# Performance work log

Hardware: AMD Instinct MI355X
Metric: run time of the kernel (lower is better)

Reference implementation:

```python
"""Hybrid autoregressive decoder trunk, two layers: interleaved + parallel token mixing with a macaron SwiGLU channel mixer.

Layer pattern: even layers use dilated sliding-window attention (ALiBi) and multi-head latent attention as parallel head groups. These share one combined input projection and one output projection, and their outputs are concatenated. Odd layers use stick-breaking attention. Every layer is [0.5*SwiGLU] -> [token mixer] -> [0.5*SwiGLU], each sub-layer pre-RMSNormed, with plain residual adds. The trunk ends with one final RMSNorm.

Input x: (BATCH, SEQ, D_MODEL) float32. Output: (BATCH, SEQ, D_MODEL).
"""
import jax, jax.numpy as jnp
from jax import lax

D_MODEL = 1024
BATCH = 16
SEQ = 2048
DEPTH = 2

N_EVEN = (DEPTH + 1) // 2
N_ODD = DEPTH // 2
D_FF = 2816
NORM_EPS = 1e-6
BLOCK = 128

A_HEADS = 8
A_HEAD_DIM = 64
A_BRANCHES = ((128, 1), (512, 4), (2048, 16))
B_HEADS = 8
B_NOPE_DIM = 64
B_ROPE_DIM = 32
B_V_DIM = 64
B_Q_RANK = 256
B_KV_RANK = 128
ROPE_THETA = 10000.0
A_QKV = 3 * A_HEADS * A_HEAD_DIM
AB_IN = A_QKV + B_Q_RANK + B_KV_RANK + B_ROPE_DIM
AB_OUT = A_HEADS * A_HEAD_DIM + B_HEADS * B_V_DIM
C_HEADS = 16
C_HEAD_DIM = 64
C_IN = 3 * C_HEADS * C_HEAD_DIM
C_OUT = C_HEADS * C_HEAD_DIM


def rmsnorm(x, g):
    xf = x.astype(jnp.float32)
    y = xf * lax.rsqrt(jnp.mean(xf * xf, axis=-1, keepdims=True) + NORM_EPS)
    return (y * g.astype(jnp.float32)).astype(x.dtype)


def swiglu(x, w_gate, w_up, w_down):
    return (jax.nn.silu(x @ w_gate) * (x @ w_up)) @ w_down


def rope(x):
    s, dr = x.shape[1], x.shape[-1]
    inv = ROPE_THETA ** (-jnp.arange(0, dr, 2, dtype=jnp.float32) / dr)
    ang = jnp.arange(s, dtype=jnp.float32)[:, None] * inv[None, :]
    cos = jnp.cos(ang)[None, :, None, :]
    sin = jnp.sin(ang)[None, :, None, :]
    xf = x.astype(jnp.float32)
    x1, x2 = xf[..., : dr // 2], xf[..., dr // 2:]
    return jnp.concatenate([x1 * cos - x2 * sin, x1 * sin + x2 * cos], axis=-1).astype(x.dtype)


def dilated_branch(q, k, v, window, dilation, slopes):
    '''One (window, dilation) branch. Query t attends to keys t, t-d, ..., t-(window/d)*d (>= 0).
    Keys are gathered by stride: the sequence is split into d residue-class subsequences, and each query attends
    within its subsequence over a causal band of window/d + 1 entries (current + previous 128-block).
    q, k, v: (b, s, h, dh). Returns normalised output (b, s, h, dh) f32, row max m and row sum l (b, s, h) f32.'''
    b, s, h, dh = q.shape
    n_back = window // dilation
    L = s // dilation
    nb = -(-L // BLOCK)
    Lp = nb * BLOCK

    def to_sub(t):
        t = t.reshape(b, L, dilation, h, dh)
        t = jnp.pad(t, ((0, 0), (0, Lp - L), (0, 0), (0, 0), (0, 0)))
        return t.reshape(b, nb, BLOCK, dilation, h, dh)

    def band(t):
        prev = jnp.pad(t, ((0, 0), (1, 0), (0, 0), (0, 0), (0, 0), (0, 0)))[:, :-1]
        return jnp.concatenate([prev, t], axis=2)

    qs = to_sub(q)
    kb = band(to_sub(k))
    vb = band(to_sub(v)).astype(jnp.float32)
    sc = jnp.einsum('bnqrhd,bnkrhd->bnrhqk', qs, kb, preferred_element_type=jnp.float32) * dh ** -0.5
    qi = jnp.arange(BLOCK)[:, None]
    kk = jnp.arange(2 * BLOCK)[None, :]
    rel = qi + BLOCK - kk
    j_abs = jnp.arange(nb)[:, None, None] * BLOCK - BLOCK + kk[None]
    valid = (rel >= 0)[None] & (rel <= n_back)[None] & (j_abs >= 0)
    bias = -slopes[:, None, None] * (rel * dilation).astype(jnp.float32)[None]
    sc = jnp.where(valid[None, :, None, None], sc + bias[None, None, None], -jnp.inf)
    m = jnp.max(sc, axis=-1)
    p = jnp.exp(sc - m[..., None])
    l = jnp.sum(p, axis=-1)
    o = jnp.einsum('bnrhqk,bnkrhd->bnqrhd', p, vb)
    m = jnp.moveaxis(m, -1, 2)
    l = jnp.moveaxis(l, -1, 2)
    o = o / l[..., None]
    o = o.reshape(b, Lp, dilation, h, dh)[:, :L].reshape(b, s, h, dh)
    m = m.reshape(b, Lp, dilation, h)[:, :L].reshape(b, s, h)
    l = l.reshape(b, Lp, dilation, h)[:, :L].reshape(b, s, h)
    return o, m, l


def dilated_attention(q, k, v):
    '''LongNet mixture of dilations. The branch outputs are combined with weights proportional to their softmax denominators.'''
    slopes = 2.0 ** (-8.0 * jnp.arange(1, A_HEADS + 1, dtype=jnp.float32) / A_HEADS)
    outs = [dilated_branch(q, k, v, w, d, slopes) for (w, d) in A_BRANCHES]
    o_all = jnp.stack([o for o, _, _ in outs])
    m_all = jnp.stack([m for _, m, _ in outs])
    l_all = jnp.stack([l for _, _, l in outs])
    den = l_all * jnp.exp(m_all - jnp.max(m_all, axis=0, keepdims=True))
    alpha = den / jnp.sum(den, axis=0, keepdims=True)
    return jnp.sum(alpha[..., None] * o_all, axis=0)


def to_blocks(t):
    b, s = t.shape[0], t.shape[1]
    return jnp.moveaxis(t.reshape((b, s // BLOCK, BLOCK) + t.shape[2:]), 1, 0)


def from_blocks(t):
    t = jnp.moveaxis(t, 0, 1)
    return t.reshape((t.shape[0], t.shape[1] * t.shape[2]) + t.shape[3:])


def mla_attention(qn, qr, kn, kr, v):
    '''Causal softmax attention of MLA. The score is q_nope.k_nope + q_rope.k_rope, with k_rope shared by all heads.
    qn, kn: (b, s, h, 64); qr: (b, s, h, 32); kr: (b, s, 32); v: (b, s, h, 64).'''
    s = qn.shape[1]
    scale = (B_NOPE_DIM + B_ROPE_DIM) ** -0.5
    kpos = jnp.arange(s)
    vf = v.astype(jnp.float32)

    def one(args):
        qn_b, qr_b, idx = args
        sc = (jnp.einsum('bqhd,bkhd->bhqk', qn_b, kn, preferred_element_type=jnp.float32)
              + jnp.einsum('bqhd,bkd->bhqk', qr_b, kr, preferred_element_type=jnp.float32)) * scale
        qpos = idx * BLOCK + jnp.arange(BLOCK)
        sc = jnp.where(kpos[None, :] <= qpos[:, None], sc, -jnp.inf)
        p = jax.nn.softmax(sc, axis=-1)
        return jnp.einsum('bhqk,bkhd->bqhd', p, vf)

    out = lax.map(one, (to_blocks(qn), to_blocks(qr), jnp.arange(s // BLOCK)))
    return from_blocks(out)


def stick_breaking_attention(q, k, v):
    '''Strictly causal stick-breaking attention with beta = sigmoid(q.k/sqrt(d)).
    A[t,s] = beta[t,s] * prod_{s<j<t} (1 - beta[t,j]), computed in log space with a reverse cumulative sum.
    q, k, v: (b, s, h, dh).'''
    s, dh = q.shape[1], q.shape[-1]
    kpos = jnp.arange(s)
    vf = v.astype(jnp.float32)

    def one(args):
        q_b, idx = args
        z = jnp.einsum('bqhd,bkhd->bhqk', q_b, k, preferred_element_type=jnp.float32) * dh ** -0.5
        qpos = idx * BLOCK + jnp.arange(BLOCK)
        strict = kpos[None, :] < qpos[:, None]
        log1m = jnp.where(strict, -jax.nn.softplus(z), 0.0)
        later = lax.cumsum(log1m, axis=3, reverse=True) - log1m
        a = jnp.where(strict, jnp.exp(jax.nn.log_sigmoid(z) + later), 0.0)
        return jnp.einsum('bhqk,bkhd->bqhd', a, vf)

    out = lax.map(one, (to_blocks(q), jnp.arange(s // BLOCK)))
    return from_blocks(out)


def mixer_ab(h, w_in, q_norm_g, w_uq, kv_norm_g, w_ukv, w_out):
    '''Even-layer mixer. One combined input projection is split into A heads and B heads; their outputs are concatenated and passed through one output projection.'''
    b, s, _ = h.shape
    proj = h @ w_in
    a_qkv = proj[..., :A_QKV].reshape(b, s, 3, A_HEADS, A_HEAD_DIM)
    c_q = proj[..., A_QKV:A_QKV + B_Q_RANK]
    c_kv = proj[..., A_QKV + B_Q_RANK:A_QKV + B_Q_RANK + B_KV_RANK]
    k_rope = proj[..., A_QKV + B_Q_RANK + B_KV_RANK:]
    o_a = dilated_attention(a_qkv[:, :, 0], a_qkv[:, :, 1], a_qkv[:, :, 2])
    q = (rmsnorm(c_q, q_norm_g) @ w_uq).reshape(b, s, B_HEADS, B_NOPE_DIM + B_ROPE_DIM)
    kv = (rmsnorm(c_kv, kv_norm_g) @ w_ukv).reshape(b, s, B_HEADS, B_NOPE_DIM + B_V_DIM)
    qn, qr = q[..., :B_NOPE_DIM], rope(q[..., B_NOPE_DIM:])
    kn, vb = kv[..., :B_NOPE_DIM], kv[..., B_NOPE_DIM:]
    kr = rope(k_rope[:, :, None, :])[:, :, 0]
    o_b = mla_attention(qn, qr, kn, kr, vb)
    o = jnp.concatenate([o_a.reshape(b, s, A_HEADS * A_HEAD_DIM),
                         o_b.reshape(b, s, B_HEADS * B_V_DIM)], axis=-1).astype(h.dtype)
    return o @ w_out


def mixer_c(h, w_in, w_out):
    b, s, _ = h.shape
    qkv = (h @ w_in).reshape(b, s, 3, C_HEADS, C_HEAD_DIM)
    o = stick_breaking_attention(qkv[:, :, 0], qkv[:, :, 1], qkv[:, :, 2])
    return o.reshape(b, s, C_OUT).astype(h.dtype) @ w_out


def setup_inputs(seed: int = 0) -> dict:
    key = jax.random.key(seed)
    ks = jax.random.split(key, 16)
    f32 = jnp.float32

    def nrm(k, shape, fan_in):
        return jax.random.normal(k, shape, f32) * fan_in ** -0.5

    def gain(k, shape):
        return 1.0 + 0.02 * jax.random.normal(k, shape, f32)

    return {
        'x': jax.random.normal(ks[0], (BATCH, SEQ, D_MODEL), f32),
        'ffn_norm_g': gain(ks[1], (DEPTH, 2, D_MODEL)),
        'mix_norm_g': gain(ks[2], (DEPTH, D_MODEL)),
        'ffn_w_gate': nrm(ks[3], (DEPTH, 2, D_MODEL, D_FF), D_MODEL),
        'ffn_w_up': nrm(ks[4], (DEPTH, 2, D_MODEL, D_FF), D_MODEL),
        'ffn_w_down': nrm(ks[5], (DEPTH, 2, D_FF, D_MODEL), D_FF),
        'ab_w_in': nrm(ks[6], (N_EVEN, D_MODEL, AB_IN), D_MODEL),
        'mla_q_norm_g': gain(ks[7], (N_EVEN, B_Q_RANK)),
        'mla_w_uq': nrm(ks[8], (N_EVEN, B_Q_RANK, B_HEADS * (B_NOPE_DIM + B_ROPE_DIM)), B_Q_RANK),
        'mla_kv_norm_g': gain(ks[9], (N_EVEN, B_KV_RANK)),
        'mla_w_ukv': nrm(ks[10], (N_EVEN, B_KV_RANK, B_HEADS * (B_NOPE_DIM + B_V_DIM)), B_KV_RANK),
        'ab_w_out': nrm(ks[11], (N_EVEN, AB_OUT, D_MODEL), AB_OUT),
        'sb_w_in': nrm(ks[12], (N_ODD, D_MODEL, C_IN), D_MODEL),
        'sb_w_out': nrm(ks[13], (N_ODD, C_OUT, D_MODEL), C_OUT),
        'final_norm_g': gain(ks[14], (D_MODEL,)),
    }


def reference(x, ffn_norm_g, mix_norm_g, ffn_w_gate, ffn_w_up, ffn_w_down, ab_w_in, mla_q_norm_g,
              mla_w_uq, mla_kv_norm_g, mla_w_ukv, ab_w_out, sb_w_in, sb_w_out, final_norm_g):
    for i in range(DEPTH):
        x = x + 0.5 * swiglu(rmsnorm(x, ffn_norm_g[i, 0]), ffn_w_gate[i, 0], ffn_w_up[i, 0], ffn_w_down[i, 0])
        h = rmsnorm(x, mix_norm_g[i])
        if i % 2 == 0:
            e = i // 2
            x = x + mixer_ab(h, ab_w_in[e], mla_q_norm_g[e], mla_w_uq[e], mla_kv_norm_g[e], mla_w_ukv[e], ab_w_out[e])
        else:
            o = i // 2
            x = x + mixer_c(h, sb_w_in[o], sb_w_out[o])
        x = x + 0.5 * swiglu(rmsnorm(x, ffn_norm_g[i, 1]), ffn_w_gate[i, 1], ffn_w_up[i, 1], ffn_w_down[i, 1])
    return rmsnorm(x, final_norm_g)
```

## Files before the change

### kernel.hip

```cpp
#include <hip/hip_runtime.h>
#include <hip/hip_cooperative_groups.h>
#include <cstdio>
#include <cstdint>
namespace cg = cooperative_groups;

__device__ __forceinline__ int opaque_tid() { int t = threadIdx.x; asm volatile("" : "+v"(t)); return t; }
namespace pg8 {
#define PG8_LAS __attribute__((address_space(3)))
typedef unsigned short bf16_t;
typedef short bf16x8 __attribute__((ext_vector_type(8)));
typedef float f32x4 __attribute__((ext_vector_type(4)));
typedef unsigned u32x4 __attribute__((ext_vector_type(4)));
constexpr int BM = 256, BK = 64, HALF = 128, HTB = HALF * BK * 2  , STAGE_BYTES = 8 * HTB, NXCD = 8, WGM = 8;

__host__ __device__ __forceinline__ int lds_byte(int r, int c) { const int st = (r >> 4) * 2 + (c >> 5), rr = r & 15, cc = c & 31, ob = rr * 64 + cc * 2; return st * 1024 + (ob ^ (((ob >> 9) & 1) << 5)); }
__host__ __device__ __forceinline__ void stage_rc(int b, int& R, int& C) { const int st = b / 1024, sb = b % 1024, swz = sb ^ (((sb >> 9) & 1) << 5); R = (st >> 1) * 16 + swz / 64; C = (st & 1) * 32 + (swz % 64) / 2; }
__host__ __device__ __forceinline__ int perm32(int rho) { const int n = rho >> 4, i = rho & 15; return 8 * (i >> 2) + 4 * n + (i & 3); }

struct Unit { int pm, pn; };
struct Gemm { const bf16_t* A; const bf16_t* Bt; int M, N, K; };

struct StaticOrder {
    int nM, nN, nwg, G, c;
    __host__ __device__ void init(int M, int N, int G_, int c_) { nM = M / BM; nN = N / BM; nwg = nM * nN; G = G_; c = c_; }
// ... 652 lines not shown
        float suf = carry; \
        _Pragma("unroll") for (int g = 3; g >= 0; --g) { \
            const float T = suf * (hi == 0 ? og[g] : 1.f); const int b = 4 * g; \
            const float l3 = T, l2 = l3 * om[b + 3], l1 = l2 * om[b + 2], l0 = l1 * om[b + 1]; \
            p[b + 3] *= l3; p[b + 2] *= l2; p[b + 1] *= l1; p[b] *= l0; \
            suf *= gs[g] * og[g]; } \
        carry = suf; \
        bf16x8 pf[2]; pf[0] = packp(p, 0); pf[1] = packp(p, 8); \
        asm volatile("s_waitcnt lgkmcnt(0)" ::: "memory"); \
        pv_tile<32>(o, (lds_cptr)wl, pf, lane); } while (0)
    bf16x8 kfA[4], kfB[4], kfC[4]; u32x4 vrA[4], vrB[4], vrC[4];
    int j = (q0 + 30) >> 5;
#define SBW_CL(x) ((x) < 0 ? 0 : (x))
    SBW_LOAD(j, kfA, vrA);
    SBW_LOAD(SBW_CL(j - 1), kfB, vrB);
    for (;;) {
        SBW_LOAD(SBW_CL(j - 2), kfC, vrC);
        SBW_TILE(j, kfA, vrA);
        if (j < 1 || !__any(carry > 0.f)) break;
        SBW_LOAD(SBW_CL(j - 3), kfA, vrA);
        SBW_TILE(j - 1, kfB, vrB);
        if (j < 2 || !__any(carry > 0.f)) break;
        SBW_LOAD(SBW_CL(j - 4), kfB, vrB);
        SBW_TILE(j - 2, kfC, vrC);
        if (j < 3 || !__any(carry > 0.f)) break;
        j -= 3;
    }
#undef SBW_CL
#undef SBW_LOAD
#undef SBW_TILE
    asm volatile("s_waitcnt lgkmcnt(0)" ::: "memory");
    store_o(o, 1.0f, O + (size_t)qpos * ldo, hi);
}

__device__ __forceinline__ void dil_unit(const bf16_t* QKV, float* scr, bf16_t* O, int b, int h, int blk, char* shm) {
    const int tid = opaque_tid(), lane = tid & 63, r32 = lane & 31, hi = lane >> 5; const int wid = __builtin_amdgcn_readfirstlane(tid >> 6);
    const int T0 = blk * 512; const size_t rb = (size_t)b * 2048;
    const bf16_t* Qh = QKV + h * 64; const bf16_t* Kh = QKV + 512 + h * 64; const bf16_t* Vh = QKV + 1024 + h * 64;
    const float sc = 0.125f * kLog2e, slope2 = __builtin_amdgcn_exp2f(-(float)(h + 1)) * kLog2e;
    char* wl = shm + wid * 4096;
    float* sO = scr; float* sM = scr + 512 * 64; float* sL = sM + 512;
#pragma unroll 1
    for (int br = 0; br < 3; ++br) {
        const int lg = 2 * br, d = 1 << lg;
        const float sl = slope2 * (float)d;
#pragma unroll 1
        for (int rep = 0; rep < 2; ++rep) {
            const int k = wid + 8 * rep, res = k & (d - 1), c = k >> lg, tq0 = T0 + res + d * 32 * c;
            const int tq = tq0 + d * r32;
            bf16x8 qf[4];
#pragma unroll
            for (int s = 0; s < 4; ++s) qf[s] = *(const bf16x8*)(Qh + (rb + tq) * 1536 + s * 16 + hi * 8);
            f32x16 o[2]; o[0] = f32x16{}; o[1] = f32x16{};
            float mrun = -1e30f, lrun = 0.f;
#define DIL_LOAD(kt, KF, VR) do { int ktv_ = (kt); asm volatile("" : "+s"(ktv_)); const int ik0_ = -128 + 32 * ktv_; \
                int tk_ = tq0 + d * (ik0_ + r32); tk_ = tk_ < 0 ? 0 : tk_; \
                _Pragma("unroll") for (int s = 0; s < 4; ++s) KF[s] = *(const bf16x8*)(Kh + (rb + tk_) * 1536 + s * 16 + hi * 8); \
                _Pragma("unroll") for (int c4 = 0; c4 < 4; ++c4) { const int key_ = (lane >> 3) + 8 * c4; int tv_ = tq0 + d * (ik0_ + key_); tv_ = tv_ < 0 ? 0 : tv_; \
                    VR[c4] = *(const u32x4*)(Vh + (rb + tv_) * 1536 + (lane & 7) * 8); } } while (0)
#define DIL_TILE(kt, KF, VR) do { int ktw_ = (kt); asm volatile("" : "+s"(ktw_)); const int ik0 = -128 + 32 * ktw_; \
                asm volatile("s_waitcnt lgkmcnt(0)" ::: "memory"); \
                _Pragma("unroll") for (int c4 = 0; c4 < 4; ++c4) { const int key = (lane >> 3) + 8 * c4, ch = lane & 7; \
                    *(u32x4*)(wl + (ch >> 2) * 2048 + key * 64 + (ch & 3) * 16) = VR[c4]; } \
                f32x16 p = f32x16{}; \
                _Pragma("unroll") for (int s = 0; s < 4; ++s) p = __builtin_amdgcn_mfma_f32_32x32x16_bf16(KF[s], qf[s], p, 0, 0, 0); \
                _Pragma("unroll") for (int r = 0; r < 16; ++r) { \
                    const int key = crow(r, hi), rel = r32 - (ik0 + key); \
                    const bool valid = (rel >= 0) && (rel <= 128) && (tq0 + d * (ik0 + key) >= 0); \
                    const float s2 = p[r] * sc - sl * (float)rel; \
                    p[r] = valid ? s2 : -INFINITY; } \
                float rm = max16(p); rm = xmax32(rm); \
                const float mn = fmaxf(mrun, rm), f = __builtin_amdgcn_exp2f(mrun - mn); mrun = mn; \
                _Pragma("unroll") for (int r = 0; r < 16; ++r) p[r] = __builtin_amdgcn_exp2f(p[r] - mn); \
                lrun = lrun * f + sum16(p); \
                _Pragma("unroll") for (int r = 0; r < 16; ++r) { o[0][r] *= f; o[1][r] *= f; } \
                bf16x8 pf[2]; pf[0] = packp(p, 0); pf[1] = packp(p, 8); \
                asm volatile("s_waitcnt lgkmcnt(0)" ::: "memory"); \
                pv_tile<32>(o, (lds_cptr)wl, pf, lane); } while (0)
#define DIL_LIVE(kt) (tq0 + d * (-128 + 32 * (kt) + 31) >= 0)
            bf16x8 kfA[4], kfB[4], kfC[4]; u32x4 vrA[4], vrB[4], vrC[4];
            DIL_LOAD(4, kfA, vrA);
            DIL_LOAD(3, kfB, vrB);
            DIL_LOAD(2, kfC, vrC);
            DIL_TILE(4, kfA, vrA);
            if (DIL_LIVE(3)) {
                DIL_LOAD(1, kfA, vrA);
                DIL_TILE(3, kfB, vrB);
                if (DIL_LIVE(2)) {
                    DIL_LOAD(0, kfB, vrB);
                    DIL_TILE(2, kfC, vrC);
                    if (DIL_LIVE(1)) {
                        DIL_TILE(1, kfA, vrA);
                        if (DIL_LIVE(0)) DIL_TILE(0, kfB, vrB);
                    }
                }
            }
#undef DIL_LIVE
#undef DIL_LOAD
#undef DIL_TILE
            float lt = xsum32(lrun);
            const int ti = tq - T0;
            float* so = sO + (size_t)ti * 64;
            if (br > 0) {
                const float ms = sM[ti], ls = sL[ti];
                const float mn = fmaxf(ms, mrun), fs = __builtin_amdgcn_exp2f(ms - mn), fb = __builtin_amdgcn_exp2f(mrun - mn);
                lt = lt * fb + ls * fs; mrun = mn;
#pragma unroll
                for (int d0 = 0; d0 < 2; ++d0)
#pragma unroll
                    for (int g = 0; g < 4; ++g) { const f32x4 st = *(const f32x4*)(so + d0 * 32 + g * 8 + hi * 4);
#pragma unroll
                        for (int j = 0; j < 4; ++j) o[d0][4 * g + j] = o[d0][4 * g + j] * fb + st[j] * fs; }
            }
            if (br < 2) {
#pragma unroll
                for (int d0 = 0; d0 < 2; ++d0)
#pragma unroll
                    for (int g = 0; g < 4; ++g) *(f32x4*)(so + d0 * 32 + g * 8 + hi * 4) = (f32x4){o[d0][4 * g], o[d0][4 * g + 1], o[d0][4 * g + 2], o[d0][4 * g + 3]};
                if (hi == 0) { sM[ti] = mrun; sL[ti] = lt; }
            } else {
                store_o(o, 1.0f / lt, O + (rb + tq) * 1024 + h * 64, hi);
            }
        }
        __threadfence_block();
        __syncthreads();
    }
}
#undef ATT_LAS
}

typedef unsigned short bf16_t;
typedef float f32x4 __attribute__((ext_vector_type(4)));
typedef unsigned u32x4 __attribute__((ext_vector_type(4)));
typedef unsigned u32x2 __attribute__((ext_vector_type(2)));
constexpr int M_TOK = 32768, DM = 1024, DFF = 2816, SEQ = 2048;
constexpr int NTHR = 512;
constexpr size_t MiB = 1u << 20;
constexpr size_t WS_ROPE = 0;
constexpr size_t WS_SS   = 1 * MiB;
constexpr size_t WS_SSQ  = 3 * MiB;
constexpr size_t WS_SSKV = 4 * MiB;
constexpr size_t WS_BAR  = 5 * MiB;
constexpr size_t WS_W    = 8 * MiB;
constexpr size_t SZ_WGU = (size_t)5632 * 1024 * 2, SZ_WD = (size_t)1024 * 2816 * 2;
constexpr size_t WS_WGU0 = WS_W;
constexpr size_t WS_WIN0 = WS_W + 4 * (SZ_WGU + SZ_WD);
constexpr size_t WS_WUQ  = WS_WIN0 + (size_t)2048 * 1024 * 2;
constexpr size_t WS_WUKV = WS_WUQ + (size_t)768 * 256 * 2;
constexpr size_t WS_WOUT0 = WS_WUKV + (size_t)1024 * 128 * 2;
constexpr size_t WS_WIN1 = WS_WOUT0 + (size_t)1024 * 1024 * 2;
constexpr size_t WS_WOUT1 = WS_WIN1 + (size_t)3072 * 1024 * 2;
constexpr size_t WS_WEND = WS_WOUT1 + (size_t)1024 * 1024 * 2;
constexpr size_t WS_XB   = 96 * MiB;
constexpr size_t WS_DIL  = 472 * MiB;
constexpr size_t WS_BIG  = 160 * MiB;
constexpr size_t WS_H    = WS_BIG;
constexpr size_t WS_AQKV = WS_BIG;
constexpr size_t WS_CQ   = WS_AQKV + 96 * MiB;
constexpr size_t WS_CKV  = WS_CQ + 16 * MiB;
constexpr size_t WS_QM   = WS_CKV + 8 * MiB;
constexpr size_t WS_KM   = WS_QM + 48 * MiB;
constexpr size_t WS_VM   = WS_KM + 48 * MiB;
constexpr size_t WS_O0   = WS_VM + 32 * MiB;
constexpr size_t WS_END0 = WS_O0 + 64 * MiB;
constexpr size_t WS_QKV1 = WS_BIG;
constexpr size_t WS_O1   = WS_QKV1 + 192 * MiB;
constexpr size_t WS_END1 = WS_O1 + 64 * MiB;
constexpr size_t WS_NEED = 512 * MiB;
static_assert(WS_WEND <= WS_XB && WS_END0 <= WS_NEED && WS_END1 <= WS_NEED && WS_H + (size_t)M_TOK * DFF * 2 <= WS_NEED, "d_ws map");
constexpr size_t DIL_SCR_BYTES = (512 * 64 + 1024) * 4;
static_assert(WS_DIL >= WS_END0 && WS_DIL + 256 * DIL_SCR_BYTES <= WS_NEED, "dilated state after the layer-0 mixer buffers");
constexpr int LDS_BYTES = 131072 + 18432 + 64;

struct Args {
    const float* x; const float* ffn_norm_g; const float* mix_norm_g; const float* w_gate; const float* w_up; const float* w_down;
    const float* ab_w_in; const float* q_norm_g; const float* w_uq; const float* kv_norm_g; const float* w_ukv; const float* ab_w_out;
    const float* sb_w_in; const float* sb_w_out; const float* final_g; float* out; unsigned char* ws; int ph_lo, ph_hi;
};

__device__ __forceinline__ unsigned f2bf(float f) { unsigned u = __builtin_bit_cast(unsigned, f); return (u + 0x7fffu + ((u >> 16) & 1u)) >> 16; }
__device__ __forceinline__ unsigned pk2(float lo, float hi) { return f2bf(lo) | (f2bf(hi) << 16); }
__device__ __forceinline__ float wave_sum(float v) {
#pragma unroll
    for (int o = 1; o < 64; o <<= 1) v += __shfl_xor(v, o);
    return v;
}
template <int MAP> __device__ __forceinline__ int wrow(int n) {
    if (MAP == 0) return n;
    return (n >> 7) * 256 + (n & 127) + (MAP == 2 ? 128 : 0);
}
__device__ __forceinline__ unsigned pkh2(float lo, float hi) { typedef _Float16 h2_ __attribute__((ext_vector_type(2))); if (!RES_FP16) return pk2(lo, hi); h2_ v = {(_Float16)lo, (_Float16)hi}; return __builtin_bit_cast(unsigned, v); }
template <int MAP, bool F16> __device__ __forceinline__ void tr_item(const float* W, int K, int N, bf16_t* WT, const float* gain, float* scr, int item, int lane) {
    const int nblk = N / 32, kb = item / nblk, nb = item % nblk, k0 = 64 * kb, n0 = 32 * nb;
    float wv[32];
    const float gl = gain ? gain[k0 + lane] : 1.0f;
#pragma unroll
    for (int i = 0; i < 32; ++i) { const int kk = 2 * i + (lane >> 5); wv[i] = W[(size_t)(k0 + kk) * N + n0 + (lane & 31)]; }
#pragma unroll
    for (int i = 0; i < 32; ++i) { const int kk = 2 * i + (lane >> 5);
        const float g0 = __builtin_bit_cast(float, __builtin_amdgcn_readlane(__builtin_bit_cast(int, gl), 2 * i)), g1 = __builtin_bit_cast(float, __builtin_amdgcn_readlane(__builtin_bit_cast(int, gl), 2 * i + 1));
        scr[kk * 33 + (lane & 31)] = wv[i] * ((lane >> 5) ? g1 : g0); }
    asm volatile("s_waitcnt lgkmcnt(0)" ::: "memory");
    const int c = lane & 7;
#pragma unroll
    for (int j = 0; j < 4; ++j) { const int n = (lane >> 3) + 8 * j; const float* s = scr + (8 * c) * 33 + n;
        u32x4 o; if (F16) { o.x = pkh2(s[0 * 33], s[1 * 33]); o.y = pkh2(s[2 * 33], s[3 * 33]); o.z = pkh2(s[4 * 33], s[5 * 33]); o.w = pkh2(s[6 * 33], s[7 * 33]); }
        else { o.x = pk2(s[0 * 33], s[1 * 33]); o.y = pk2(s[2 * 33], s[3 * 33]); o.z = pk2(s[4 * 33], s[5 * 33]); o.w = pk2(s[6 * 33], s[7 * 33]); }
        *(u32x4*)(WT + (size_t)wrow<MAP>(n0 + n) * K + k0 + 8 * c) = o; }
    asm volatile("s_waitcnt lgkmcnt(0)" ::: "memory");
}

struct TrP { const float* W; const float* gain; bf16_t* WT; int K, N, map, item; };
__device__ __forceinline__ void tr_load(const TrP& p, int lane, float (&wv)[32], float& gl) {
    const int nblk = p.N / 32, kb = p.item / nblk, nb = p.item % nblk, k0 = 64 * kb, n0 = 32 * nb;
    gl = p.gain ? p.gain[k0 + lane] : 1.0f;
#pragma unroll
    for (int i = 0; i < 32; ++i) { const int kk = 2 * i + (lane >> 5); wv[i] = p.W[(size_t)(k0 + kk) * p.N + n0 + (lane & 31)]; }
}
__device__ __forceinline__ void tr_store(const TrP& p, int lane, const float (&wv)[32], float gl, float* scr) {
    const int nblk = p.N / 32, kb = p.item / nblk, nb = p.item % nblk, k0 = 64 * kb, n0 = 32 * nb;
#pragma unroll
    for (int i = 0; i < 32; ++i) { const int kk = 2 * i + (lane >> 5);
        const float g0 = __builtin_bit_cast(float, __builtin_amdgcn_readlane(__builtin_bit_cast(int, gl), 2 * i)), g1 = __builtin_bit_cast(float, __builtin_amdgcn_readlane(__builtin_bit_cast(int, gl), 2 * i + 1));
        scr[kk * 33 + (lane & 31)] = wv[i] * ((lane >> 5) ? g1 : g0); }
    asm volatile("s_waitcnt lgkmcnt(0)" ::: "memory");
    const int c = lane & 7;
#pragma unroll
    for (int j = 0; j < 4; ++j) { const int n = (lane >> 3) + 8 * j; const float* s = scr + (8 * c) * 33 + n;
        u32x4 o; o.x = pkh2(s[0 * 33], s[1 * 33]); o.y = pkh2(s[2 * 33], s[3 * 33]); o.z = pkh2(s[4 * 33], s[5 * 33]); o.w = pkh2(s[6 * 33], s[7 * 33]);
        const int nn = n0 + n; const int rowd = (p.map == 0) ? nn : (nn >> 7) * 256 + (nn & 127) + (p.map == 2 ? 128 : 0);
        *(u32x4*)(p.WT + (size_t)rowd * p.K + k0 + 8 * c) = o; }
    asm volatile("s_waitcnt lgkmcnt(0)" ::: "memory");
}

#define LAS __attribute__((address_space(3)))
#define XB_TMO      128
#define XB_XCNT(j)  (256  + 64 * (j))
#define XB_XSUB(j)  (1280 + 64 * (j))
#define XB_XGEN(j)  (2304 + 64 * (j))
#define XB_TOP      3328
#define XB_TOPGEN   3392
#define XCD_BAR_WORDS 3456
#define XB_SPIN_CAP (1u << 18)

__device__ __forceinline__ unsigned xb_ld(unsigned* p)              { return __hip_atomic_load(p, __ATOMIC_RELAXED, __HIP_MEMORY_SCOPE_AGENT); }
__device__ __forceinline__ unsigned xb_add(unsigned* p, unsigned v) { return __hip_atomic_fetch_add(p, v, __ATOMIC_RELAXED, __HIP_MEMORY_SCOPE_AGENT); }
__device__ __forceinline__ unsigned xb_xcc_id() { return (unsigned)__builtin_amdgcn_s_getreg((3 << 11) | 20) & 0xFu; }
#define XB_SPIN(cond, bar) do { unsigned _sp = 0; while (cond) { __builtin_amdgcn_s_sleep(1); \
    if ((++_sp & 255u) == 0u) { if (xb_ld(&(bar)[XB_TMO])) break; if (_sp > XB_SPIN_CAP) { atomicAdd(&(bar)[XB_TMO], 1u); break; } } } } while (0)

struct XcdBarrier {
    unsigned* bar; unsigned x;
    volatile LAS unsigned* st;
};

__device__ __forceinline__ XcdBarrier xcd_barrier_post(unsigned* bar, volatile LAS unsigned* st) {
    XcdBarrier b; b.bar = bar; b.x = xb_xcc_id(); b.st = st;
    if (threadIdx.x == 0) (void)xb_add(&bar[XB_XCNT(b.x)], 1u);
    return b;
}
__device__ __forceinline__ void xcd_barrier_complete(unsigned* bar, unsigned x, unsigned& nloc, unsigned& nx) {
    const unsigned G = gridDim.x * gridDim.y * gridDim.z;
    unsigned sum, cnt, mine, sp = 0u;
    for (;;) {
        sum = 0u; cnt = 0u; mine = 0u;
#pragma unroll
        for (unsigned j = 0; j < 16; ++j) { const unsigned c = xb_ld(&bar[XB_XCNT(j)]); sum += c; cnt += (c > 0u) ? 1u : 0u; mine = (j == x) ? c : mine; }
        if (sum == G) break;
        __builtin_amdgcn_s_sleep(1);
        if ((++sp & 255u) == 0u) { if (xb_ld(&bar[XB_TMO])) break; if (sp > XB_SPIN_CAP) { atomicAdd(&bar[XB_TMO], 1u); break; } }
    }
    nloc = mine > 0u ? mine : 1u; nx = cnt > 0u ? cnt : 1u;
}

__device__ __forceinline__ void xcd_barrier(const XcdBarrier& b) {
    asm volatile("s_waitcnt vmcnt(0)" ::: "memory");
    __syncthreads();
    if (threadIdx.x == 0) {
        unsigned* bar = b.bar;
        __builtin_amdgcn_s_waitcnt(0);
        unsigned nloc = b.st[0], nx = b.st[1];
        if (nloc == 0u) { xcd_barrier_complete(bar, b.x, nloc, nx); b.st[0] = nloc; b.st[1] = nx; }
        const unsigned old = xb_add(&bar[XB_XSUB(b.x)], 1u);
        const unsigned gen = old / nloc;
        if (old + 1u == (gen + 1u) * nloc) {
            __builtin_amdgcn_fence(__ATOMIC_RELEASE, "agent");
            asm volatile("s_waitcnt vmcnt(0)" ::: "memory");
            const unsigned og = xb_add(&bar[XB_TOP], 1u);
            const unsigned tg = og / nx;
            if (og + 1u == (tg + 1u) * nx) xb_add(&bar[XB_TOPGEN], 1u);
            else XB_SPIN(xb_ld(&bar[XB_TOPGEN]) == tg, bar);
            __builtin_amdgcn_fence(__ATOMIC_ACQUIRE, "agent");
            xb_add(&bar[XB_XGEN(b.x)], 1u);
            asm volatile("s_waitcnt vmcnt(0)" ::: "memory");
        } else {
            XB_SPIN(xb_ld(&bar[XB_XGEN(b.x)]) == gen, bar);
            __builtin_amdgcn_fence(__ATOMIC_ACQUIRE, "agent");
            asm volatile("s_waitcnt vmcnt(0)" ::: "memory");
        }
    }
    __syncthreads();
}

__device__ __forceinline__ void grid_bar(unsigned* bar, unsigned nblk, unsigned& gen) {
    asm volatile("s_waitcnt vmcnt(0)" ::: "memory");
    __syncthreads();
    gen += 1u;
    if (threadIdx.x == 0) {
        __builtin_amdgcn_fence(__ATOMIC_RELEASE, "agent");
        asm volatile("s_waitcnt vmcnt(0)" ::: "memory");
        const unsigned target = gen * nblk;
        const unsigned old = __hip_atomic_fetch_add(bar, 1u, __ATOMIC_RELAXED, __HIP_MEMORY_SCOPE_AGENT);
        unsigned* flag = bar + 64;
        if (old + 1u == target) __hip_atomic_store(flag, gen, __ATOMIC_RELAXED, __HIP_MEMORY_SCOPE_AGENT);
        else { unsigned spins = 0; while (__hip_atomic_load(flag, __ATOMIC_RELAXED, __HIP_MEMORY_SCOPE_AGENT) < gen) { __builtin_amdgcn_s_sleep(2); if (++spins > (1u << 24)) break; } }
        __builtin_amdgcn_fence(__ATOMIC_ACQUIRE, "agent");
        asm volatile("s_waitcnt vmcnt(0)" ::: "memory");
    }
    __syncthreads();
}

__global__ void __launch_bounds__(NTHR, 2) mk_fwd(Args a) {
    extern __shared__ __attribute__((aligned(16))) unsigned char lds[];
    cg::grid_group grid = cg::this_grid();
    const int G = gridDim.x, bid = blockIdx.x;
    unsigned char* ws = a.ws;
    float* rope = (float*)(ws + WS_ROPE); float* ss = (float*)(ws + WS_SS); float* ssq = (float*)(ws + WS_SSQ); float* sskv = (float*)(ws + WS_SSKV);
    bf16_t* XB = (bf16_t*)(ws + WS_XB); bf16_t* H = (bf16_t*)(ws + WS_H);
    PG8_LAS unsigned char* glds = (PG8_LAS unsigned char*)lds;
    int ph = 0;
    unsigned* gbar = (unsigned*)(ws + WS_BAR); unsigned gen = 0u; (void)gen;
    volatile LAS unsigned* xst = (volatile LAS unsigned*)((LAS unsigned char*)lds + 131072 + 18432);
    if (threadIdx.x < 2) xst[threadIdx.x] = 0u;
    __syncthreads();
    const XcdBarrier xbar = xcd_barrier_post(gbar, xst);
#ifndef PROBE_REPEAT
#define PROBE_REPEAT -1
#endif
#define PHASE_BEGIN if (ph >= a.ph_lo && ph < a.ph_hi) { for (int rep_ = (ph == PROBE_REPEAT ? 2 : 1); rep_ > 0; --rep_) {
#define PHASE_END(dosync_) } if ((dosync_) && ph + 1 < a.ph_hi) { if (a.ph_lo > 1000000) grid.sync(); xcd_barrier(xbar); } } ++ph;

    PHASE_BEGIN
    {
        const int tid = opaque_tid(), lane = tid & 63, wave = __builtin_amdgcn_readfirstlane(tid >> 6);
        float* scr = (float*)(lds + wave * 16384);
        const int gw = bid * 8 + wave, NGW = G * 8;
        constexpr int I_GU = 16 * 88, I_D = 44 * 32, I_IN0 = 16 * 61, I_UQ = 4 * 24, I_UKV = 2 * 32, I_O = 16 * 32, I_IN1 = 16 * 96;
        constexpr int NITEMS = 4 * (2 * I_GU + I_D) + I_IN0 + I_UQ + I_UKV + I_O + I_IN1 + I_O;
        auto get_item = [&](int it) __attribute__((always_inline)) -> TrP {
            TrP p; int r = it;
            if (r < 4 * (2 * I_GU + I_D)) {
                const int f = r / (2 * I_GU + I_D); r -= f * (2 * I_GU + I_D);
                bf16_t* wgu = (bf16_t*)(ws + WS_WGU0 + f * (SZ_WGU + SZ_WD)); bf16_t* wd = (bf16_t*)(ws + WS_WGU0 + f * (SZ_WGU + SZ_WD) + SZ_WGU);
                const float* g = a.ffn_norm_g + f * 1024;
                if (r < I_GU) p = TrP{a.w_gate + (size_t)f * 1024 * 2816, g, wgu, 1024, 2816, 1, r};
                else if (r < 2 * I_GU) p = TrP{a.w_up + (size_t)f * 1024 * 2816, g, wgu, 1024, 2816, 2, r - I_GU};
                else p = TrP{a.w_down + (size_t)f * 2816 * 1024, nullptr, wd, 2816, 1024, 0, r - 2 * I_GU};
                return p;
            }
            r -= 4 * (2 * I_GU + I_D);
            if (r < I_IN0) return TrP{a.ab_w_in, a.mix_norm_g, (bf16_t*)(ws + WS_WIN0), 1024, 1952, 0, r}; r -= I_IN0;
            if (r < I_UQ) return TrP{a.w_uq, a.q_norm_g, (bf16_t*)(ws + WS_WUQ), 256, 768, 0, r}; r -= I_UQ;
            if (r < I_UKV) return TrP{a.w_ukv, a.kv_norm_g, (bf16_t*)(ws + WS_WUKV), 128, 1024, 0, r}; r -= I_UKV;
            if (r < I_O) return TrP{a.ab_w_out, nullptr, (bf16_t*)(ws + WS_WOUT0), 1024, 1024, 0, r}; r -= I_O;
            if (r < I_IN1) return TrP{a.sb_w_in, a.mix_norm_g + 1024, (bf16_t*)(ws + WS_WIN1), 1024, 3072, 0, r}; r -= I_IN1;
            return TrP{a.sb_w_out, nullptr, (bf16_t*)(ws + WS_WOUT1), 1024, 1024, 0, r};
        };
        if (gw < NITEMS) {
            TrP cur = get_item(gw); float wv[32], gl; tr_load(cur, lane, wv, gl);
            for (int it = gw; it < NITEMS; it += NGW) {
                const int itn = (it + NGW < NITEMS) ? it + NGW : it;
                const TrP nxt = get_item(itn); float wn[32], gn; tr_load(nxt, lane, wn, gn);
                tr_store(cur, lane, wv, gl, scr);
                cur = nxt; gl = gn;
#pragma unroll
                for (int i = 0; i < 32; ++i) wv[i] = wn[i];
            }
        }
        { u32x4* z = (u32x4*)(ws + WS_WIN0 + (size_t)1952 * 1024 * 2); const int nz = 96 * 1024 * 2 / 16;
          for (int i = bid * NTHR + tid; i < nz; i += G * NTHR) z[i] = u32x4{0u, 0u, 0u, 0u}; }
        for (int i = bid * NTHR + tid; i < 2048 * 16; i += G * NTHR) {
            const int pos = i >> 4, fi = i & 15; double inv = 1.0;
            for (int q = 0; q < fi; ++q) inv *= 0.5623413251903491;
            const double rev = (double)pos * inv * 0.15915494309189535; const double fr = rev - (double)(long long)rev;
            const float ang = (float)(fr * 6.283185307179586);
            float sv, cv; sincosf(ang, &sv, &cv);
            rope[pos * 32 + fi] = cv; rope[pos * 32 + 16 + fi] = sv;
        }
        for (int m0 = gw; m0 < M_TOK; m0 += 4 * NGW) {
            f32x4 v[4][4];
#pragma unroll
            for (int q = 0; q < 4; ++q)
#pragma unroll
                for (int j = 0; j < 4; ++j) v[q][j] = ((const f32x4*)(a.x + (size_t)(m0 + q * NGW) * 1024) + lane)[64 * j];
#pragma unroll
            for (int q = 0; q < 4; ++q) { const int m = m0 + q * NGW; float s = 0.f;
                unsigned long long* o8 = (unsigned long long*)(XB + (size_t)m * 1024) + lane;
#pragma unroll
                for (int j = 0; j < 4; ++j) { const f32x4 w = v[q][j]; s += (w[0] * w[0] + w[1] * w[1]) + (w[2] * w[2] + w[3] * w[3]);
                    o8[64 * j] = (unsigned long long)pkh2(w[0], w[1]) | ((unsigned long long)pkh2(w[2], w[3]) << 32); }
                s = wave_sum(s);
                if (lane < 16) ss[(size_t)m * 16 + lane] = (lane == 0) ? s : 0.f; }
        }
        __syncthreads();
    }
    PHASE_END(true)

#define GEMM_PHASE(EPI, E, Aptr, Bptr, Nn, Kk) do { int kk_ = (Kk), nn_ = (Nn); asm volatile("" : "+s"(kk_), "+s"(nn_)); pg8::Gemm g_{(const bf16_t*)(Aptr), (const bf16_t*)(Bptr), M_TOK, nn_, kk_}; pg8::StaticOrder S_; S_.init(M_TOK, nn_, G, bid); \
        pg8::gemm_phase<EPI, pg8::StaticOrder, true, true>(glds, g_, S_, E); } while (0)

#pragma unroll 1
    for (int layer = 0; layer < 2; ++layer) {
#pragma unroll 1
        for (int half = 0; half < 2; ++half) {
            const int f = layer * 2 + half;
            const bf16_t* wgu = (const bf16_t*)(ws + WS_WGU0 + f * (SZ_WGU + SZ_WD)); const bf16_t* wd = (const bf16_t*)(ws + WS_WGU0 + f * (SZ_WGU + SZ_WD) + SZ_WGU);
            PHASE_BEGIN
            { pg8::EpiGU E{ss, H}; GEMM_PHASE(pg8::EpiGU, E, XB, wgu, 5632, 1024); }
            PHASE_END(true)
            PHASE_BEGIN
                        { if (f == 0) { pg8::EpiResidT<true> E{a.x, XB, ss, (rep_ == 2) ? 0.f : 0.5f, (float*)(lds + 131072)}; GEMM_PHASE(pg8::EpiResidT<true>, E, H, wd, 1024, 2816); }
              else { pg8::EpiResidT<false> E{a.x, XB, ss, (rep_ == 2) ? 0.f : 0.5f, (float*)(lds + 131072)}; GEMM_PHASE(pg8::EpiResidT<false>, E, H, wd, 1024, 2816); } }
            PHASE_END(true)
            if (half == 1) continue;
            if (layer == 0) {
                bf16_t* AQKV = (bf16_t*)(ws + WS_AQKV); bf16_t* CQ = (bf16_t*)(ws + WS_CQ); bf16_t* CKV = (bf16_t*)(ws + WS_CKV);
                bf16_t* QM = (bf16_t*)(ws + WS_QM); bf16_t* KM = (bf16_t*)(ws + WS_KM); bf16_t* VM = (bf16_t*)(ws + WS_VM); bf16_t* O0 = (bf16_t*)(ws + WS_O0);
                PHASE_BEGIN
                { pg8::EpiInAB E{ss, AQKV, CQ, CKV, KM, ssq, sskv, rope}; GEMM_PHASE(pg8::EpiInAB, E, XB, ws + WS_WIN0, 2048, 1024); }
                PHASE_END(true)
                PHASE_BEGIN
                { pg8::EpiUQ E{ssq, QM, rope}; GEMM_PHASE(pg8::EpiUQ, E, CQ, ws + WS_WUQ, 768, 256); }
                { pg8::EpiUKV E{sskv, KM, VM}; GEMM_PHASE(pg8::EpiUKV, E, CKV, ws + WS_WUKV, 1024, 128); }
                __syncthreads();
                for (int u = bid; u < 512; u += G) {
                    const int blk = u & 3, h = (u >> 2) & 7, b = u >> 5;
                    att::dil_unit(AQKV, (float*)(ws + WS_DIL + (size_t)bid * DIL_SCR_BYTES), O0, b, h, blk, (char*)lds);
                }
                PHASE_END(true)
                PHASE_BEGIN
                for (int i = 0; i < 4; ++i) {
                    const int v = bid + i * G; if (v >= 1024) break;
                    const int c = v & 255, rnd = v >> 8, bh = c >> 1, s = c & 1;
                    const int qb = (rnd == 0) ? s : (rnd == 1) ? 7 - s : (rnd == 2) ? 2 + s : 5 - s;
                    const int b = bh >> 3, h = bh & 7; const size_t rb = (size_t)b * 2048;
                    att::attn_unit<96, 0>(QM + rb * 768 + h * 96, 768, KM + rb * 768 + h * 96, 768, VM + rb * 512 + h * 64, 512, O0 + rb * 1024 + 512 + h * 64, 1024, qb, (char*)lds,
                                          0.10206207261596575f * att::kLog2e);
                }
                __syncthreads();
                PHASE_END(true)
                PHASE_BEGIN
                { pg8::EpiResidT<false> E{a.x, XB, ss, (rep_ == 2) ? 0.f : 1.0f, (float*)(lds + 131072)}; GEMM_PHASE(pg8::EpiResidT<false>, E, O0, ws + WS_WOUT0, 1024, 1024); }
                PHASE_END(true)
            } else {
                bf16_t* QKV = (bf16_t*)(ws + WS_QKV1); bf16_t* O1 = (bf16_t*)(ws + WS_O1);
                PHASE_BEGIN
                { pg8::EpiScale E{ss, QKV, 3072}; GEMM_PHASE(pg8::EpiScale, E, XB, ws + WS_WIN1, 3072, 1024); }
                PHASE_END(true)
                PHASE_BEGIN
                {
                    const int tid = opaque_tid(), lane = tid & 63, wave = __builtin_amdgcn_readfirstlane(tid >> 6);
                    for (int bh = bid; bh < 256; bh += G) {
                        const int b = bh >> 4, h = bh & 15; const size_t rb = (size_t)b * 2048;
                        for (int rnd = 7; rnd >= 0; --rnd)
                            att::sb_wave_unit(QKV + rb * 3072 + h * 64, QKV + rb * 3072 + 1024 + h * 64, QKV + rb * 3072 + 2048 + h * 64, 3072, O1 + rb * 1024 + h * 64, 1024, (rnd * 8 + wave) * 32, (char*)lds + wave * 4096, lane);
                    }
                }
                __syncthreads();
                PHASE_END(true)
                PHASE_BEGIN
                { pg8::EpiResidT<false> E{a.x, XB, ss, (rep_ == 2) ? 0.f : 1.0f, (float*)(lds + 131072)}; GEMM_PHASE(pg8::EpiResidT<false>, E, O1, ws + WS_WOUT1, 1024, 1024); }
                PHASE_END(true)
            }
        }
    }
    PHASE_BEGIN
    {
        const int tid = opaque_tid(), lane = tid & 63, wave = __builtin_amdgcn_readfirstlane(tid >> 6);
        const int gw = bid * 8 + wave, NGW = G * 8;
        f32x4 gv[4];
#pragma unroll
        for (int j = 0; j < 4; ++j) gv[j] = ((const f32x4*)a.final_g + lane)[64 * j];
        for (int m0 = gw; m0 < M_TOK; m0 += 4 * NGW) {
            u32x2 v[4][4]; float sq[4];
#pragma unroll
            for (int q = 0; q < 4; ++q) { const int m = m0 + q * NGW; sq[q] = (lane < 16) ? ss[(size_t)m * 16 + lane] : 0.f;
#pragma unroll
                for (int j = 0; j < 4; ++j) v[q][j] = ((const u32x2*)(XB + (size_t)m * 1024) + lane)[64 * j]; }
#pragma unroll
            for (int q = 0; q < 4; ++q) { const int m = m0 + q * NGW; const float rs = __builtin_amdgcn_rsqf(wave_sum(sq[q]) * (1.0f / 1024.0f) + 1e-6f);
                f32x4* xr = (f32x4*)(a.out + (size_t)m * 1024) + lane;
#pragma unroll
                for (int j = 0; j < 4; ++j) xr[64 * j] = pg8::unpk4h(v[q][j]) * rs * gv[j]; }
        }
    }
    PHASE_END(false)
#undef PHASE_BEGIN
#undef PHASE_END
#undef GEMM_PHASE
}

extern "C" void kernel_launch(void* const* d_in, const int* in_sizes, int n_in, void* d_out, int out_size, void* d_ws, size_t ws_size, hipStream_t stream) {
    static int grid = 0;
    if (grid == 0) {
        if (n_in != 15 || in_sizes[0] != M_TOK * DM || out_size != M_TOK * DM || ws_size < WS_NEED) {
            fprintf(stderr, "kernel_launch: unexpected shapes (n_in %d in0 %d out %d ws %zu)\n", n_in, n_in > 0 ? in_sizes[0] : -1, out_size, ws_size); grid = -1; return; }
        int dev = 0, cus = 0, per_cu = 0;
        (void)hipGetDevice(&dev); (void)hipDeviceGetAttribute(&cus, hipDeviceAttributeMultiprocessorCount, dev);
        if (hipFuncSetAttribute((const void*)mk_fwd, hipFuncAttributeMaxDynamicSharedMemorySize, LDS_BYTES) != hipSuccess) { fprintf(stderr, "kernel_launch: hipFuncSetAttribute failed\n"); grid = -1; return; }
        if (hipOccupancyMaxActiveBlocksPerMultiprocessor(&per_cu, (const void*)mk_fwd, NTHR, LDS_BYTES) != hipSuccess || per_cu < 1) { fprintf(stderr, "kernel_launch: occupancy query failed (%d)\n", per_cu); per_cu = 1; }
        (void)hipGetLastError();
        grid = cus * 1;
        if (grid <= 0) grid = 256;
    }
    if (grid < 0) return;
    Args a{};
    a.x = (const float*)d_in[0]; a.ffn_norm_g = (const float*)d_in[1]; a.mix_norm_g = (const float*)d_in[2]; a.w_gate = (const float*)d_in[3]; a.w_up = (const float*)d_in[4]; a.w_down = (const float*)d_in[5];
    a.ab_w_in = (const float*)d_in[6]; a.q_norm_g = (const float*)d_in[7]; a.w_uq = (const float*)d_in[8]; a.kv_norm_g = (const float*)d_in[9]; a.w_ukv = (const float*)d_in[10]; a.ab_w_out = (const float*)d_in[11];
    a.sb_w_in = (const float*)d_in[12]; a.sb_w_out = (const float*)d_in[13]; a.final_g = (const float*)d_in[14]; a.out = (float*)d_out; a.ws = (unsigned char*)d_ws;
    a.ph_lo = 0; a.ph_hi = 1000;
    if (hipMemsetAsync((char*)d_ws + WS_BAR, 0, 16384, stream) != hipSuccess) { fprintf(stderr, "kernel_launch: memset of the barrier words failed\n"); return; }
    void* args[] = {&a};
    hipError_t e = hipLaunchCooperativeKernel((const void*)mk_fwd, dim3(grid), dim3(NTHR), args, LDS_BYTES, stream);
    if (e != hipSuccess) fprintf(stderr, "kernel_launch: cooperative launch failed: %s (grid %d)\n", hipGetErrorString(e), grid);
}
```

Measured before the change: 3.211 ms.

## Map attention work per XCD and use XCD-local barriers at independent seams

Reassigns the dilated-attention, MLA-attention and stick-breaking work units so that each XCD handles two whole batch elements. At phase seams whose data dependencies stay within one XCD, the full cross-XCD barrier is replaced with a cheaper barrier over that XCD's 32 workgroups. This local mode turns on only after a runtime check that the workgroup-to-XCD mapping matches the expected layout. The launcher now refuses any device without exactly 256 CUs, and the barrier memset region is enlarged to cover the new counters.

```diff
diff --git a/kernel.hip b/kernel.hip
--- a/kernel.hip
+++ b/kernel.hip
@@ -978,6 +978,23 @@
     __syncthreads();
 }
 
+#define LB_SUB(j) (4096 + 64 * (j))
+#define LB_GEN(j) (5120 + 64 * (j))
+#define LB_MISMATCH 6144
+__device__ __forceinline__ void xcd_local_barrier(const XcdBarrier& b) {
+    asm volatile("s_waitcnt vmcnt(0)" ::: "memory");
+    __syncthreads();
+    if (threadIdx.x == 0) {
+        unsigned* bar = b.bar;
+        const unsigned old = xb_add(&bar[LB_SUB(b.x)], 1u), gen = old / 32u;
+        if (old + 1u == (gen + 1u) * 32u) xb_add(&bar[LB_GEN(b.x)], 1u);
+        else XB_SPIN(xb_ld(&bar[LB_GEN(b.x)]) == gen, bar);
+        __builtin_amdgcn_fence(__ATOMIC_ACQUIRE, "agent");
+        asm volatile("s_waitcnt vmcnt(0)" ::: "memory");
+    }
+    __syncthreads();
+}
+
 __device__ __forceinline__ void grid_bar(unsigned* bar, unsigned nblk, unsigned& gen) {
     asm volatile("s_waitcnt vmcnt(0)" ::: "memory");
     __syncthreads();
@@ -1010,11 +1027,17 @@
     if (threadIdx.x < 2) xst[threadIdx.x] = 0u;
     __syncthreads();
     const XcdBarrier xbar = xcd_barrier_post(gbar, xst);
+    if (threadIdx.x == 0 && xbar.x != (blockIdx.x & 7u)) (void)xb_add(&gbar[LB_MISMATCH], 1u);
+    bool localmode = false;
 #ifndef PROBE_REPEAT
 #define PROBE_REPEAT -1
 #endif
 #define PHASE_BEGIN if (ph >= a.ph_lo && ph < a.ph_hi) { for (int rep_ = (ph == PROBE_REPEAT ? 2 : 1); rep_ > 0; --rep_) {
-#define PHASE_END(dosync_) } if ((dosync_) && ph + 1 < a.ph_hi) { if (a.ph_lo > 1000000) grid.sync(); xcd_barrier(xbar); } } ++ph;
+#define SEAM_LOCAL(p_) ((0x5BBAu >> (p_)) & 1u)
+#define PHASE_END(dosync_) } if ((dosync_) && ph + 1 < a.ph_hi) { if (a.ph_lo > 1000000) grid.sync(); \
+        if (localmode && ph < 16 && SEAM_LOCAL(ph)) xcd_local_barrier(xbar); else xcd_barrier(xbar); \
+        if (ph == 0) { unsigned okc = 0u; for (int j = 0; j < 8; ++j) okc += (xb_ld(&gbar[XB_XCNT(j)]) == 32u) ? 1u : 0u; \
+            localmode = (G == 256) && (okc == 8u) && (xb_ld(&gbar[LB_MISMATCH]) == 0u) && (a.ph_lo == 0); } } } ++ph;
 
     PHASE_BEGIN
     {
@@ -1109,17 +1132,16 @@
                 { pg8::EpiUQ E{ssq, QM, rope}; GEMM_PHASE(pg8::EpiUQ, E, CQ, ws + WS_WUQ, 768, 256); }
                 { pg8::EpiUKV E{sskv, KM, VM}; GEMM_PHASE(pg8::EpiUKV, E, CKV, ws + WS_WUKV, 1024, 128); }
                 __syncthreads();
-                for (int u = bid; u < 512; u += G) {
-                    const int blk = u & 3, h = (u >> 2) & 7, b = u >> 5;
-                    att::dil_unit(AQKV, (float*)(ws + WS_DIL + (size_t)bid * DIL_SCR_BYTES), O0, b, h, blk, (char*)lds);
+                {
+                    const int xg = bid & 7, li = bid >> 3, h = li >> 2, blk = li & 3;
+                    for (int r = 0; r < 2; ++r) att::dil_unit(AQKV, (float*)(ws + WS_DIL + (size_t)bid * DIL_SCR_BYTES), O0, 2 * xg + r, h, blk, (char*)lds);
                 }
                 PHASE_END(true)
                 PHASE_BEGIN
                 for (int i = 0; i < 4; ++i) {
-                    const int v = bid + i * G; if (v >= 1024) break;
-                    const int c = v & 255, rnd = v >> 8, bh = c >> 1, s = c & 1;
-                    const int qb = (rnd == 0) ? s : (rnd == 1) ? 7 - s : (rnd == 2) ? 2 + s : 5 - s;
-                    const int b = bh >> 3, h = bh & 7; const size_t rb = (size_t)b * 2048;
+                    const int xg = bid & 7, li = bid >> 3, h = li >> 2, p = li & 3;
+                    const int b = 2 * xg + (i >> 1); const int qb = (i & 1) ? p : 7 - p;
+                    const size_t rb = (size_t)b * 2048;
                     att::attn_unit<96, 0>(QM + rb * 768 + h * 96, 768, KM + rb * 768 + h * 96, 768, VM + rb * 512 + h * 64, 512, O0 + rb * 1024 + 512 + h * 64, 1024, qb, (char*)lds,
                                           0.10206207261596575f * att::kLog2e);
                 }
@@ -1136,10 +1158,13 @@
                 PHASE_BEGIN
                 {
                     const int tid = opaque_tid(), lane = tid & 63, wave = __builtin_amdgcn_readfirstlane(tid >> 6);
-                    for (int bh = bid; bh < 256; bh += G) {
-                        const int b = bh >> 4, h = bh & 15; const size_t rb = (size_t)b * 2048;
-                        for (int rnd = 7; rnd >= 0; --rnd)
-                            att::sb_wave_unit(QKV + rb * 3072 + h * 64, QKV + rb * 3072 + 1024 + h * 64, QKV + rb * 3072 + 2048 + h * 64, 3072, O1 + rb * 1024 + h * 64, 1024, (rnd * 8 + wave) * 32, (char*)lds + wave * 4096, lane);
+                    {
+                        const int xg = bid & 7, li = bid >> 3, p = li & 3;
+                        for (int rr = 0; rr < 4; ++rr) {
+                            const int bhl = rr * 8 + (li >> 2), b = 2 * xg + (bhl >> 4), h = bhl & 15; const size_t rb = (size_t)b * 2048;
+                            for (int k = 1; k >= 0; --k)
+                                att::sb_wave_unit(QKV + rb * 3072 + h * 64, QKV + rb * 3072 + 1024 + h * 64, QKV + rb * 3072 + 2048 + h * 64, 3072, O1 + rb * 1024 + h * 64, 1024, (p * 16 + k * 8 + wave) * 32, (char*)lds + wave * 4096, lane);
+                        }
                     }
                 }
                 __syncthreads();
@@ -1187,7 +1212,7 @@
         if (hipOccupancyMaxActiveBlocksPerMultiprocessor(&per_cu, (const void*)mk_fwd, NTHR, LDS_BYTES) != hipSuccess || per_cu < 1) { fprintf(stderr, "kernel_launch: occupancy query failed (%d)\n", per_cu); per_cu = 1; }
         (void)hipGetLastError();
         grid = cus * 1;
-        if (grid <= 0) grid = 256;
+        if (grid != 256) { fprintf(stderr, "kernel_launch: built for a 256-CU device (the phase programs assume 256 workgroups); found %d CUs, nothing launched\n", cus); grid = -1; return; }
     }
     if (grid < 0) return;
     Args a{};
@@ -1195,7 +1220,7 @@
     a.ab_w_in = (const float*)d_in[6]; a.q_norm_g = (const float*)d_in[7]; a.w_uq = (const float*)d_in[8]; a.kv_norm_g = (const float*)d_in[9]; a.w_ukv = (const float*)d_in[10]; a.ab_w_out = (const float*)d_in[11];
     a.sb_w_in = (const float*)d_in[12]; a.sb_w_out = (const float*)d_in[13]; a.final_g = (const float*)d_in[14]; a.out = (float*)d_out; a.ws = (unsigned char*)d_ws;
     a.ph_lo = 0; a.ph_hi = 1000;
-    if (hipMemsetAsync((char*)d_ws + WS_BAR, 0, 16384, stream) != hipSuccess) { fprintf(stderr, "kernel_launch: memset of the barrier words failed\n"); return; }
+    if (hipMemsetAsync((char*)d_ws + WS_BAR, 0, 32768, stream) != hipSuccess) { fprintf(stderr, "kernel_launch: memset of the barrier words failed\n"); return; }
     void* args[] = {&a};
     hipError_t e = hipLaunchCooperativeKernel((const void*)mk_fwd, dim3(grid), dim3(NTHR), args, LDS_BYTES, stream);
     if (e != hipSuccess) fprintf(stderr, "kernel_launch: cooperative launch failed: %s (grid %d)\n", hipGetErrorString(e), grid);
```

After: 3.208 ms. About the same (-0.1%).
